# Kernel tuning notes

Measured on AMD Instinct MI355X. Metric: run time of the kernel, lower is better.

## Reference

```python
"""Hybrid decoder block with parallel head groups: an S5 diagonal state-space group and a gated DeltaNet group.

Inputs:
  x : (BATCH, SEQ, D_MODEL) float32 residual stream
  p : (DEPTH, BATCH, SEQ, PLE_DIM) float32 per-layer input embeddings
  plus all learned parameters (stacked over DEPTH).
Output:
  (BATCH, SEQ, D_MODEL) float32, after the final RMSNorm.

Per layer: h += W_out [S5(u_s) * silu(z_s) ; GDN(q,k,v) * silu(z_d)] with all branch inputs taken
from one combined input projection of RMSNorm(h); then h += sigmoid(h W_g) * RMSNorm(p[i] W_p).
"""
import math
import jax, jax.numpy as jnp
from jax import lax

D_MODEL = 1024
BATCH = 16
SEQ = 2048
DEPTH = 1

D_MIX = D_MODEL
D_SSM = D_MIX // 2
D_DN = D_MIX - D_SSM
SSM_GROUP = 16
SSM_GROUPS = D_SSM // SSM_GROUP
SSM_STATE = 64
DN_HEAD_DIM = 128
DN_HEADS = D_DN // DN_HEAD_DIM
DN_CONV = 4
DN_CHUNK = 64
PLE_DIM = 256
NORM_EPS = 1e-6

SPLIT_1 = D_SSM
SPLIT_2 = SPLIT_1 + D_SSM
SPLIT_3 = SPLIT_2 + D_DN
SPLIT_4 = SPLIT_3 + D_DN
SPLIT_5 = SPLIT_4 + D_DN
SPLIT_6 = SPLIT_5 + D_DN
SPLIT_7 = SPLIT_6 + DN_HEADS
D_IN_PROJ = SPLIT_7 + DN_HEADS


def rms_norm(x, g):
    xf = x.astype(jnp.float32)
    y = xf * lax.rsqrt(jnp.mean(xf * xf, axis=-1, keepdims=True) + NORM_EPS)
    return (y * g.astype(jnp.float32)).astype(x.dtype)


def l2_normalize(x):
    return x * lax.rsqrt(jnp.sum(x * x, axis=-1, keepdims=True) + NORM_EPS)


def _complex_linear_combine(earlier, later):
    a1r, a1i, b1r, b1i = earlier
    a2r, a2i, b2r, b2i = later
    ar = a2r * a1r - a2i * a1i
    ai = a2r * a1i + a2i * a1r
    br = a2r * b1r - a2i * b1i + b2r
    bi = a2r * b1i + a2i * b1r + b2i
    return (ar, ai, br, bi)


def s5_branch(u, A_re, A_im, B_re, B_im, C_re, C_im, D, log_dt, w_glu, b_glu):
    """S5 MIMO diagonal SSM per group of 16 channels, ZOH discretisation, then GELU + GLU.
    u: (B, L, D_SSM) -> (B, L, D_SSM) float32"""
    f32 = jnp.float32
    bsz, L, _ = u.shape
    uf = u.astype(f32)
    ug = uf.reshape(bsz, L, SSM_GROUPS, SSM_GROUP)
    dt = jnp.exp(log_dt.astype(f32))[:, None]
    lr = A_re.astype(f32)
    li = A_im.astype(f32)
    mag = jnp.exp(lr * dt)
    ang = li * dt
    ab_r = mag * jnp.cos(ang)
    ab_i = mag * jnp.sin(ang)
    den = lr * lr + li * li
    nr = ab_r - 1.0
    ni = ab_i
    cr = (nr * lr + ni * li) / den
    ci = (ni * lr - nr * li) / den
    Br = B_re.astype(f32)
    Bi = B_im.astype(f32)
    bb_r = cr[..., None] * Br - ci[..., None] * Bi
    bb_i = cr[..., None] * Bi + ci[..., None] * Br
    bu_r = jnp.einsum('gph,blgh->blgp', bb_r, ug)
    bu_i = jnp.einsum('gph,blgh->blgp', bb_i, ug)
    a_r = jnp.broadcast_to(ab_r, (1, L) + ab_r.shape)
    a_i = jnp.broadcast_to(ab_i, (1, L) + ab_i.shape)
    _, _, s_r, s_i = lax.associative_scan(_complex_linear_combine, (a_r, a_i, bu_r, bu_i), axis=1)
    y = (jnp.einsum('ghp,blgp->blgh', C_re.astype(f32), s_r)
         - jnp.einsum('ghp,blgp->blgh', C_im.astype(f32), s_i))
    y = y.reshape(bsz, L, D_SSM) + D.astype(f32) * uf
    y = jax.nn.gelu(y)
    y = y * jax.nn.sigmoid(y @ w_glu.astype(f32) + b_glu.astype(f32))
    return y


def causal_depthwise_conv(x, w):
    K, C = w.shape
    return lax.conv_general_dilated(x, w[:, None, :], window_strides=(1,), padding=((K - 1, 0),),
                                    dimension_numbers=('NWC', 'WIO', 'NWC'), feature_group_count=C)


def chunk_gated_delta_rule(q, k, v, g, beta):
    """q,k: (B,L,H,Dk) (q pre-scaled), v: (B,L,H,Dv), g: log decay (B,L,H), beta: (B,L,H).
    Recurrence S_t = exp(g_t) S_{t-1} (I - beta_t k_t k_t^T) + beta_t k_t v_t^T, o_t = S_t^T q_t."""
    f32 = jnp.float32
    bsz, L, H, Dk = q.shape
    Dv = v.shape[-1]
    C = DN_CHUNK
    N = L // C

    def to_chunks(t):
        return t.reshape(bsz, N, C, H, -1).transpose(0, 1, 3, 2, 4)

    q, k, v = to_chunks(q), to_chunks(k), to_chunks(v)
    g = g.reshape(bsz, N, C, H).transpose(0, 1, 3, 2)
    beta = beta.reshape(bsz, N, C, H).transpose(0, 1, 3, 2)
    g = jnp.cumsum(g, axis=-1)
    causal = jnp.tril(jnp.ones((C, C), dtype=bool))
    strict = jnp.tril(jnp.ones((C, C), dtype=bool), k=-1)
    diff = g[..., :, None] - g[..., None, :]
    decay = jnp.where(causal, jnp.exp(jnp.where(causal, diff, 0.0)), 0.0)
    k_beta = k * beta[..., None]
    v_beta = v * beta[..., None]
    lower = jnp.where(strict, jnp.einsum('bnhid,bnhjd->bnhij', k_beta, k) * decay, 0.0)
    tri = lower + jnp.eye(C, dtype=f32)
    rhs = jnp.concatenate([v_beta, k_beta * jnp.exp(g)[..., None]], axis=-1)
    sol = lax.linalg.triangular_solve(tri, rhs, left_side=True, lower=True, unit_diagonal=True)
    u = sol[..., :Dv]
    w = sol[..., Dv:]
    attn_intra = jnp.where(causal, jnp.einsum('bnhid,bnhjd->bnhij', q, k) * decay, 0.0)

    def step(S, inp):
        q_c, k_c, u_c, w_c, g_c, a_c = inp
        v_new = u_c - jnp.einsum('bhck,bhkv->bhcv', w_c, S)
        o = (jnp.einsum('bhck,bhkv->bhcv', q_c * jnp.exp(g_c)[..., None], S)
             + jnp.einsum('bhij,bhjv->bhiv', a_c, v_new))
        g_last = g_c[..., -1]
        k_dec = k_c * jnp.exp(g_last[..., None] - g_c)[..., None]
        S = S * jnp.exp(g_last)[..., None, None] + jnp.einsum('bhck,bhcv->bhkv', k_dec, v_new)
        return S, o

    xs = tuple(jnp.moveaxis(t, 1, 0) for t in (q, k, u, w, g, attn_intra))
    S0 = jnp.zeros((bsz, H, Dk, Dv), dtype=f32)
    _, o = lax.scan(step, S0, xs)
    o = jnp.moveaxis(o, 0, 1).transpose(0, 1, 3, 2, 4).reshape(bsz, L, H, Dv)
    return o


def gated_deltanet_branch(q, k, v, z, b_raw, a_raw, conv_w, A_log, dt_bias, norm_g):
    """Gated DeltaNet head group. q,k,v,z: (B,L,D_DN); b_raw,a_raw: (B,L,DN_HEADS) -> (B,L,D_DN)"""
    f32 = jnp.float32
    bsz, L, _ = q.shape
    qkv = jnp.concatenate([q, k, v], axis=-1).astype(f32)
    qkv = jax.nn.silu(causal_depthwise_conv(qkv, conv_w.astype(f32)))
    q, k, v = jnp.split(qkv, [D_DN, 2 * D_DN], axis=-1)
    q = l2_normalize(q.reshape(bsz, L, DN_HEADS, DN_HEAD_DIM)) * (DN_HEAD_DIM ** -0.5)
    k = l2_normalize(k.reshape(bsz, L, DN_HEADS, DN_HEAD_DIM))
    v = v.reshape(bsz, L, DN_HEADS, DN_HEAD_DIM)
    beta = jax.nn.sigmoid(b_raw.astype(f32))
    g = -jnp.exp(A_log.astype(f32)) * jax.nn.softplus(a_raw.astype(f32) + dt_bias.astype(f32))
    o = chunk_gated_delta_rule(q, k, v, g, beta)
    zf = z.astype(f32).reshape(bsz, L, DN_HEADS, DN_HEAD_DIM)
    o = rms_norm(o, norm_g) * jax.nn.silu(zf)
    return o.reshape(bsz, L, D_DN)


def setup_inputs(seed: int = 0) -> dict:
    key = jax.random.key(seed)
    ks = jax.random.split(key, 24)
    f32 = jnp.float32
    nrm = lambda k, s, sc: jax.random.normal(k, s, f32) * sc
    x = jax.random.normal(ks[0], (BATCH, SEQ, D_MODEL), f32)
    p = jax.random.normal(ks[1], (DEPTH, BATCH, SEQ, PLE_DIM), f32)
    norm_mix_g = 1.0 + nrm(ks[2], (DEPTH, D_MODEL), 0.02)
    w_in = nrm(ks[3], (DEPTH, D_MODEL, D_IN_PROJ), D_MODEL ** -0.5)
    n_idx = jnp.arange(SSM_STATE, dtype=f32)
    ssm_A_re = -0.5 + nrm(ks[4], (DEPTH, SSM_GROUPS, SSM_STATE), 0.01)
    ssm_A_im = math.pi * n_idx + nrm(ks[5], (DEPTH, SSM_GROUPS, SSM_STATE), 0.01)
    ssm_B_re = nrm(ks[6], (DEPTH, SSM_GROUPS, SSM_STATE, SSM_GROUP), (2 * SSM_GROUP) ** -0.5)
    ssm_B_im = nrm(ks[7], (DEPTH, SSM_GROUPS, SSM_STATE, SSM_GROUP), (2 * SSM_GROUP) ** -0.5)
    ssm_C_re = nrm(ks[8], (DEPTH, SSM_GROUPS, SSM_GROUP, SSM_STATE), SSM_STATE ** -0.5)
    ssm_C_im = nrm(ks[9], (DEPTH, SSM_GROUPS, SSM_GROUP, SSM_STATE), SSM_STATE ** -0.5)
    ssm_D = nrm(ks[10], (DEPTH, D_SSM), 1.0)
    ssm_log_dt = jax.random.uniform(ks[11], (DEPTH, SSM_GROUPS), f32, math.log(1e-3), math.log(1e-1))
    ssm_w_glu = nrm(ks[12], (DEPTH, D_SSM, D_SSM), D_SSM ** -0.5)
    ssm_b_glu = nrm(ks[13], (DEPTH, D_SSM), 0.01)
    dn_conv_w = nrm(ks[14], (DEPTH, DN_CONV, 3 * D_DN), DN_CONV ** -0.5)
    dn_A_log = jnp.log(jax.random.uniform(ks[15], (DEPTH, DN_HEADS), f32, 1.0, 16.0))
    dt0 = jnp.exp(jax.random.uniform(ks[16], (DEPTH, DN_HEADS), f32, math.log(1e-3), math.log(1e-1)))
    dn_dt_bias = dt0 + jnp.log(-jnp.expm1(-dt0))
    dn_norm_g = 1.0 + nrm(ks[17], (DEPTH, DN_HEAD_DIM), 0.02)
    w_out = nrm(ks[18], (DEPTH, D_MIX, D_MODEL), D_MIX ** -0.5)
    w_ple_proj = nrm(ks[19], (DEPTH, PLE_DIM, D_MODEL), PLE_DIM ** -0.5)
    ple_norm_g = 1.0 + nrm(ks[20], (DEPTH, D_MODEL), 0.02)
    w_ple_gate = nrm(ks[21], (DEPTH, D_MODEL, D_MODEL), D_MODEL ** -0.5)
    final_norm_g = 1.0 + nrm(ks[22], (D_MODEL,), 0.02)
    return {"x": x, "p": p, "norm_mix_g": norm_mix_g, "w_in": w_in,
            "ssm_A_re": ssm_A_re, "ssm_A_im": ssm_A_im, "ssm_B_re": ssm_B_re, "ssm_B_im": ssm_B_im,
            "ssm_C_re": ssm_C_re, "ssm_C_im": ssm_C_im, "ssm_D": ssm_D, "ssm_log_dt": ssm_log_dt,
            "ssm_w_glu": ssm_w_glu, "ssm_b_glu": ssm_b_glu,
            "dn_conv_w": dn_conv_w, "dn_A_log": dn_A_log, "dn_dt_bias": dn_dt_bias, "dn_norm_g": dn_norm_g,
            "w_out": w_out, "w_ple_proj": w_ple_proj, "ple_norm_g": ple_norm_g, "w_ple_gate": w_ple_gate,
            "final_norm_g": final_norm_g}


def reference(x, p, norm_mix_g, w_in, ssm_A_re, ssm_A_im, ssm_B_re, ssm_B_im, ssm_C_re, ssm_C_im,
              ssm_D, ssm_log_dt, ssm_w_glu, ssm_b_glu, dn_conv_w, dn_A_log, dn_dt_bias, dn_norm_g,
              w_out, w_ple_proj, ple_norm_g, w_ple_gate, final_norm_g):
    h = x
    for i in range(DEPTH):
        a = rms_norm(h, norm_mix_g[i])
        proj = a @ w_in[i]
        u_s, z_s, q, k, v, z_d, b_raw, a_raw = jnp.split(
            proj, [SPLIT_1, SPLIT_2, SPLIT_3, SPLIT_4, SPLIT_5, SPLIT_6, SPLIT_7], axis=-1)
        y_s = s5_branch(u_s, ssm_A_re[i], ssm_A_im[i], ssm_B_re[i], ssm_B_im[i], ssm_C_re[i],
                        ssm_C_im[i], ssm_D[i], ssm_log_dt[i], ssm_w_glu[i], ssm_b_glu[i])
        y_s = y_s * jax.nn.silu(z_s.astype(jnp.float32))
        y_d = gated_deltanet_branch(q, k, v, z_d, b_raw, a_raw, dn_conv_w[i], dn_A_log[i],
                                    dn_dt_bias[i], dn_norm_g[i])
        mix = jnp.concatenate([y_s, y_d], axis=-1).astype(h.dtype) @ w_out[i]
        h = h + mix
        e = rms_norm(p[i] @ w_ple_proj[i], ple_norm_g[i])
        h = h + jax.nn.sigmoid(h @ w_ple_gate[i]) * e
    return rms_norm(h, final_norm_g)
```

## Files before the change

kernel.hip:

```cpp
#include <hip/hip_runtime.h>
#include <hip/hip_cooperative_groups.h>
#include <cstdio>
namespace cg = cooperative_groups;

#ifndef REP0
#define REP0 1
#endif
#ifndef REP1
#define REP1 1
#endif
#ifndef REP2
#define REP2 1
#endif
#ifndef REP3
#define REP3 1
#endif
#ifndef REP4
#define REP4 1
#endif
#ifndef MULTI_LAUNCH
#define MULTI_LAUNCH 0
#endif

typedef _Float16 h16;
typedef __attribute__((ext_vector_type(8))) _Float16 h16x8;
typedef __attribute__((ext_vector_type(4))) _Float16 h16x4;
typedef __attribute__((ext_vector_type(4))) float f32x4;
typedef __attribute__((ext_vector_type(2))) float v2f;

#define MFMA(a, b, c) __builtin_amdgcn_mfma_f32_16x16x32_f16((a), (b), (c), 0, 0, 0)

constexpr int T_TOK = 32768;
constexpr int SEQ = 2048;
constexpr int NPH = 8;
constexpr int LDP = 3072;
constexpr int SMEM_BYTES = 72704;

constexpr size_t SZ_WIN = (size_t)3200 * 1024 * 2;
constexpr size_t SZ_WGLU = (size_t)512 * 512 * 2;
constexpr size_t SZ_WOUT = (size_t)1024 * 1024 * 2;
constexpr size_t SZ_WPP = (size_t)1024 * 256 * 2;
constexpr size_t SZ_WGATE = (size_t)1024 * 1024 * 2;
constexpr size_t OFF_WIN = 0;
constexpr size_t OFF_WGLU = OFF_WIN + SZ_WIN;
constexpr size_t OFF_WOUT = OFF_WGLU + SZ_WGLU;
constexpr size_t OFF_WPP = OFF_WOUT + SZ_WOUT;
constexpr size_t OFF_WGATE = OFF_WPP + SZ_WPP;
constexpr size_t OFF_PB = OFF_WGATE + SZ_WGATE;
constexpr size_t OFF_PROJ = OFF_PB + (size_t)T_TOK * 256 * 2;
constexpr size_t OFF_AB = OFF_PROJ + (size_t)T_TOK * LDP * 2;
constexpr size_t OFF_KTAB = OFF_AB + (size_t)T_TOK * 8 * 4;
constexpr size_t OFF_ETAB = OFF_KTAB + (size_t)32 * 33 * 256 * 2;
constexpr size_t OFF_FTAB = OFF_ETAB + (size_t)32 * 128 * 512 * 2;
constexpr size_t OFF_ALPOW = OFF_FTAB + (size_t)32 * 512 * 128 * 2;
constexpr size_t OFF_DL = OFF_ALPOW + (size_t)32 * 64 * 2 * 4;
constexpr size_t OFF_EPART = OFF_DL + (size_t)2048 * 4;
constexpr size_t OFF_OPART = OFF_EPART + (size_t)T_TOK * 16 * 4;
constexpr size_t OFF_MIXIN = OFF_OPART + (size_t)T_TOK * 16 * 4;
constexpr size_t OFF_WP = OFF_MIXIN + (size_t)T_TOK * 1024 * 2;
constexpr size_t OFF_QGP = OFF_WP + (size_t)2048 * 64 * 128 * 2;
constexpr size_t OFF_KDT = OFF_QGP + (size_t)2048 * 64 * 128 * 2;
constexpr size_t OFF_UT = OFF_KDT + (size_t)2048 * 128 * 64 * 2;
constexpr size_t OFF_ATP = OFF_UT + (size_t)2048 * 128 * 64 * 2;
constexpr size_t OFF_EH = OFF_ATP + (size_t)2048 * 64 * 64 * 2;
constexpr size_t OFF_BAR = OFF_EH + (size_t)T_TOK * 1024 * 2;
constexpr size_t WS_END = OFF_BAR + 16384;
constexpr size_t OFF_CTR = OFF_BAR + 15360;
constexpr size_t OUT_OFF_A0 = 0;
constexpr size_t OUT_OFF_SF = 0;
constexpr size_t OUT_OFF_YPRE = (size_t)T_TOK * 1024 * 2;
constexpr size_t OUT_OFF_ZT = OUT_OFF_YPRE + (size_t)T_TOK * 512 * 2;

struct Params {
  const float* in[23];
  float* out;
  unsigned char* ws;
  int ph_lo, ph_hi;
};

enum { I_X = 0, I_P, I_NMG, I_WIN, I_ARE, I_AIM, I_BRE, I_BIM, I_CRE, I_CIM, I_D, I_LOGDT, I_WGLU, I_BGLU,
       I_CONVW, I_ALOG, I_DTB, I_DNG, I_WOUT, I_WPP, I_PLEG, I_WGATE, I_FING };

__device__ __forceinline__ float wave_sum(float v) {
#pragma unroll
  for (int o = 32; o > 0; o >>= 1) v += __shfl_xor(v, o);
  return v;
}
__device__ __forceinline__ float sum16(float v) {
  v += __shfl_xor(v, 1); v += __shfl_xor(v, 2); v += __shfl_xor(v, 4); v += __shfl_xor(v, 8);
  return v;
}
__device__ __forceinline__ float sigmoidf_(float x) { return __builtin_amdgcn_rcpf(1.f + __expf(-x)); }
__device__ __forceinline__ float siluf_(float x) { return x * __builtin_amdgcn_rcpf(1.f + __expf(-x)); }
__device__ __forceinline__ float gelu_tanh(float y) {
  float z = 0.7978845608028654f * (y + 0.044715f * y * y * y);
  return y * __builtin_amdgcn_rcpf(1.f + __expf(-2.f * z));
}
__device__ __forceinline__ h16x8 pack8(f32x4 lo, f32x4 hi) {
  h16x8 r;
  r[0] = (h16)lo[0]; r[1] = (h16)lo[1]; r[2] = (h16)lo[2]; r[3] = (h16)lo[3];
  r[4] = (h16)hi[0]; r[5] = (h16)hi[1]; r[6] = (h16)hi[2]; r[7] = (h16)hi[3];
  return r;
}
__device__ __forceinline__ int perm_pos(int n) { return (n & ~31) + (((n & 15) >> 2) << 3) + (((n >> 4) & 1) << 2) + (n & 3); }
__device__ __forceinline__ int perm_inv(int pos) {
  int q5 = pos & 31, qq = q5 >> 3, jj = q5 & 7;
  return (pos & ~31) + (jj < 4 ? 4 * qq + jj : 16 + 4 * qq + (jj - 4));
}

__device__ void transpose_w(const float* __restrict__ W, int K, int N, int Npad, h16* __restrict__ WT, int t, float* tile) {
  const int ntn = Npad / 64;
  const int kt = t / ntn, nt = t % ntn, k0 = kt * 64, n0 = nt * 64;
  const int tx = threadIdx.x & 63, ty = threadIdx.x >> 6;
  for (int r = 0; r < 16; ++r) {
    int k = ty * 16 + r, n = n0 + tx;
    tile[k * 65 + tx] = (n < N) ? W[(size_t)(k0 + k) * N + n] : 0.f;
  }
  __syncthreads();
  for (int r = 0; r < 16; ++r) {
    int n = ty * 16 + r;
    WT[(size_t)(n0 + n) * K + k0 + tx] = (h16)tile[tx * 65 + n];
  }
  __syncthreads();
}

__device__ void ssm_table_item(const Params& p, int g, int d, float* lds) {
  float2* sAp = (float2*)lds;
  float2* sW = sAp + 64;
  const int tid = threadIdx.x;
  h16* KTAB = (h16*)(p.ws + OFF_KTAB);
  h16* ETAB = (h16*)(p.ws + OFF_ETAB);
  h16* FTAB = (h16*)(p.ws + OFF_FTAB);
  float* ALPOW = (float*)(p.ws + OFF_ALPOW);
  float* sBr = lds + 256; float* sBi = sBr + 1024; float* sCr = sBi + 1024; float* sCi = sCr + 16 * 65;
  {
    const float4 vbr = ((const float4*)(p.in[I_BRE] + g * 1024))[tid], vbi = ((const float4*)(p.in[I_BIM] + g * 1024))[tid];
    const float4 vcr = ((const float4*)(p.in[I_CRE] + g * 1024))[tid], vci = ((const float4*)(p.in[I_CIM] + g * 1024))[tid];
    *(float4*)(sBr + tid * 4) = vbr; *(float4*)(sBi + tid * 4) = vbi;
    const int ch = (tid * 4) >> 6, cp = (tid * 4) & 63;
    sCr[ch * 65 + cp] = vcr.x; sCr[ch * 65 + cp + 1] = vcr.y; sCr[ch * 65 + cp + 2] = vcr.z; sCr[ch * 65 + cp + 3] = vcr.w;
    sCi[ch * 65 + cp] = vci.x; sCi[ch * 65 + cp + 1] = vci.y; sCi[ch * 65 + cp + 2] = vci.z; sCi[ch * 65 + cp + 3] = vci.w;
  }
  if (tid < 64) {
    const int pp = tid;
    float lr = p.in[I_ARE][g * 64 + pp], li = p.in[I_AIM][g * 64 + pp], dt = expf(p.in[I_LOGDT][g]);
    float mag = expf(lr * dt), ang = li * dt;
    float abr = mag * cosf(ang), abi = mag * sinf(ang);
    float nr = abr - 1.f, ni = abi, den = lr * lr + li * li;
    float cr = (nr * lr + ni * li) / den, ci = (ni * lr - nr * li) / den;
    float apr = 1.f, api = 0.f;
    for (int k = 0; k < d; ++k) { float t0 = apr * abr - api * abi; api = apr * abi + api * abr; apr = t0; }
    sAp[pp] = make_float2(apr, api);
    sW[pp] = make_float2(apr * cr - api * ci, apr * ci + api * cr);
    if (d == 32) { ALPOW[(g * 64 + pp) * 2] = apr; ALPOW[(g * 64 + pp) * 2 + 1] = api; }
  }
  __syncthreads();
  if (d < 32) {
    {
      const int h = tid >> 4, hp = tid & 15;
      float acc = 0.f;
#pragma unroll 8
      for (int pp = 0; pp < 64; ++pp) {
        float2 W = sW[pp];
        float br = sBr[pp * 16 + hp], bi = sBi[pp * 16 + hp];
        float wbr = W.x * br - W.y * bi, wbi = W.x * bi + W.y * br;
        float cr = sCr[h * 65 + pp], ci = sCi[h * 65 + pp];
        acc += cr * wbr - ci * wbi;
      }
      KTAB[(size_t)(g * 33 + d + 1) * 256 + h * 16 + hp] = (h16)acc;
      if (d == 0) KTAB[(size_t)(g * 33) * 256 + tid] = (h16)0.f;
    }
    {
      const int i = 31 - d;
#pragma unroll
      for (int r = 0; r < 4; ++r) {
        int idx = tid + 256 * r, pp = idx >> 4, hp = idx & 15;
        float2 W = sW[pp];
        float br = sBr[pp * 16 + hp], bi = sBi[pp * 16 + hp];
        float wbr = W.x * br - W.y * bi, wbi = W.x * bi + W.y * br;
        ETAB[((size_t)g * 128 + pp) * 512 + i * 16 + hp] = (h16)wbr;
        ETAB[((size_t)g * 128 + 64 + pp) * 512 + i * 16 + hp] = (h16)wbi;
      }
    }
  }
  if (d >= 1) {
    const int j = d - 1;
#pragma unroll
    for (int r = 0; r < 4; ++r) {
      int idx = tid + 256 * r, h = idx >> 6, pp = idx & 63;
      float2 Ap = sAp[pp];
      float cr = sCr[h * 65 + pp], ci = sCi[h * 65 + pp];
      float re = cr * Ap.x - ci * Ap.y, im = cr * Ap.y + ci * Ap.x;
      FTAB[((size_t)g * 512 + j * 16 + h) * 128 + pp] = (h16)re;
      FTAB[((size_t)g * 512 + j * 16 + h) * 128 + 64 + pp] = (h16)(-im);
    }
  }
  __syncthreads();
}

__device__ void phase0(const Params& p, unsigned char* smem) {
  const int bid = blockIdx.x, nb = gridDim.x, tid = threadIdx.x, wid = tid >> 6, lane = tid & 63;
  float* tile = (float*)smem;
  for (int t = bid; t < 1440; t += nb) {
    if (t < 800) transpose_w(p.in[I_WIN], 1024, 3080, 3200, (h16*)(p.ws + OFF_WIN), t, tile);
    else if (t < 864) transpose_w(p.in[I_WGLU], 512, 512, 512, (h16*)(p.ws + OFF_WGLU), t - 800, tile);
    else if (t < 1120) transpose_w(p.in[I_WOUT], 1024, 1024, 1024, (h16*)(p.ws + OFF_WOUT), t - 864, tile);
    else if (t < 1184) transpose_w(p.in[I_WPP], 256, 1024, 1024, (h16*)(p.ws + OFF_WPP), t - 1120, tile);
    else transpose_w(p.in[I_WGATE], 1024, 1024, 1024, (h16*)(p.ws + OFF_WGATE), t - 1184, tile);
  }
  for (int it = bid; it < 32 * 33; it += nb) ssm_table_item(p, it / 33, it % 33, (float*)smem);
  {
    h16* A0 = (h16*)((unsigned char*)p.out + OUT_OFF_A0);
    const float* x = p.in[I_X];
    const float4* g4 = (const float4*)p.in[I_NMG];
    for (int row = bid * 4 + wid; row < T_TOK; row += nb * 4) {
      const float4* xr = (const float4*)(x + (size_t)row * 1024);
      float4 v[4];
      float ss = 0.f;
#pragma unroll
      for (int i = 0; i < 4; ++i) {
        v[i] = xr[lane + i * 64];
        ss += v[i].x * v[i].x + v[i].y * v[i].y + v[i].z * v[i].z + v[i].w * v[i].w;
      }
      ss = wave_sum(ss);
      float rstd = rsqrtf(ss * (1.f / 1024.f) + 1e-6f);
#pragma unroll
      for (int i = 0; i < 4; ++i) {
        float4 g = g4[lane + i * 64];
        h16x4 o;
        o[0] = (h16)(v[i].x * rstd * g.x); o[1] = (h16)(v[i].y * rstd * g.y);
        o[2] = (h16)(v[i].z * rstd * g.z); o[3] = (h16)(v[i].w * rstd * g.w);
        *(h16x4*)(A0 + (size_t)row * 1024 + (lane + i * 64) * 4) = o;
      }
    }
  }
  {
    h16* PB = (h16*)(p.ws + OFF_PB);
    const float4* p4 = (const float4*)p.in[I_P];
    const size_t n4 = (size_t)T_TOK * 256 / 4;
    for (size_t i = (size_t)bid * 256 + tid; i < n4; i += (size_t)nb * 256) {
      float4 v = p4[i];
      h16x4 o;
      o[0] = (h16)v.x; o[1] = (h16)v.y; o[2] = (h16)v.z; o[3] = (h16)v.w;
      *(h16x4*)(PB + i * 4) = o;
    }
  }
}

enum { EPI_PROJ = 0, EPI_GLU, EPI_PLE, EPI_OUT, EPI_GATE };

template <int EPI>
__device__ __forceinline__ void gemm_tile(const Params& p, const h16* __restrict__ A, int lda, const h16* __restrict__ Bt, int ldb,
                                          int K, int brow, int bcol, unsigned char* smem) {
  const int tid = threadIdx.x, wid = tid >> 6, lane = tid & 63, wr = wid >> 1, wc = wid & 1, fr = lane & 15, fq = lane >> 4;
  f32x4 acc[4][4];
#pragma unroll
  for (int m = 0; m < 4; ++m)
#pragma unroll
    for (int n = 0; n < 4; ++n) acc[m][n] = f32x4{0.f, 0.f, 0.f, 0.f};
  const int nk = K / 64;
  const h16* ga[4]; const h16* gb[4];
#pragma unroll
  for (int i = 0; i < 4; ++i) {
    const int L = tid + 256 * i, row = L >> 3, cs = (L & 7) ^ (row & 7);
    ga[i] = A + (size_t)(brow + row) * lda + cs * 8;
    gb[i] = Bt + (size_t)(bcol + row) * ldb + cs * 8;
  }
#define GEMM_STAGE(t_, buf_) do { \
    unsigned char* sa_ = smem + (buf_) * 32768 + tid * 16; \
    _Pragma("unroll") for (int i_ = 0; i_ < 4; ++i_) { \
      __builtin_amdgcn_global_load_lds((const unsigned*)(ga[i_] + (t_) * 64), (unsigned*)(sa_ + i_ * 4096), 16, 0, 0); \
      __builtin_amdgcn_global_load_lds((const unsigned*)(gb[i_] + (t_) * 64), (unsigned*)(sa_ + 16384 + i_ * 4096), 16, 0, 0); \
    } \
  } while (0)
  GEMM_STAGE(0, 0);
  for (int t = 0; t < nk; ++t) {
    asm volatile("s_waitcnt vmcnt(0)" ::: "memory");
    __syncthreads();
    if (t + 1 < nk) GEMM_STAGE(t + 1, (t + 1) & 1);
    const unsigned char* SA = smem + (t & 1) * 32768;
    const unsigned char* SB = SA + 16384;
#pragma unroll
    for (int kk = 0; kk < 2; ++kk) {
      h16x8 af[4], bf[4];
      const int pos = ((kk * 4 + fq) ^ (fr & 7)) << 4;
#pragma unroll
      for (int m = 0; m < 4; ++m) {
        af[m] = *(const h16x8*)(SA + (wr * 64 + m * 16 + fr) * 128 + pos);
        bf[m] = *(const h16x8*)(SB + (wc * 64 + m * 16 + fr) * 128 + pos);
      }
#pragma unroll
      for (int m = 0; m < 4; ++m)
#pragma unroll
        for (int n = 0; n < 4; ++n) acc[m][n] = MFMA(af[m], bf[n], acc[m][n]);
    }
  }
#undef GEMM_STAGE
  __syncthreads();
  float* CT = (float*)smem;
#pragma unroll
  for (int m = 0; m < 4; ++m)
#pragma unroll
    for (int n = 0; n < 4; ++n)
#pragma unroll
      for (int j = 0; j < 4; ++j) CT[(wr * 64 + m * 16 + fq * 4 + j) * 132 + wc * 64 + n * 16 + fr] = acc[m][n][j];
  __syncthreads();
  const int c4 = tid & 31;
#pragma unroll 2
  for (int it = 0; it < 16; ++it) {
    const int rl = it * 8 + (tid >> 5);
    const size_t row = (size_t)brow + rl;
    const int col = bcol + c4 * 4;
    const float4 v = *(const float4*)(CT + rl * 132 + c4 * 4);
    if constexpr (EPI == EPI_PROJ) {
      if (bcol < 3072) {
        h16x4 o; o[0] = (h16)v.x; o[1] = (h16)v.y; o[2] = (h16)v.z; o[3] = (h16)v.w;
        *(h16x4*)((h16*)(p.ws + OFF_PROJ) + row * LDP + col) = o;
      } else if (c4 < 2) {
        *(float4*)((float*)(p.ws + OFF_AB) + row * 8 + c4 * 4) = v;
      }
    } else if constexpr (EPI == EPI_GLU) {
      const h16x4 y = *(const h16x4*)((const h16*)((unsigned char*)p.out + OUT_OFF_YPRE) + row * 512 + col);
      const h16x4 z = *(const h16x4*)((const h16*)(p.ws + OFF_PROJ) + row * LDP + 512 + col);
      const float4 bb = *(const float4*)(p.in[I_BGLU] + col);
      h16x4 o;
      o[0] = (h16)((float)y[0] * sigmoidf_(v.x + bb.x) * siluf_((float)z[0]));
      o[1] = (h16)((float)y[1] * sigmoidf_(v.y + bb.y) * siluf_((float)z[1]));
      o[2] = (h16)((float)y[2] * sigmoidf_(v.z + bb.z) * siluf_((float)z[2]));
      o[3] = (h16)((float)y[3] * sigmoidf_(v.w + bb.w) * siluf_((float)z[3]));
      *(h16x4*)((h16*)(p.ws + OFF_MIXIN) + row * 1024 + col) = o;
    } else if constexpr (EPI == EPI_PLE) {
      h16x4 o; o[0] = (h16)v.x; o[1] = (h16)v.y; o[2] = (h16)v.z; o[3] = (h16)v.w;
      *(h16x4*)((h16*)(p.ws + OFF_EH) + row * 1024 + col) = o;
      float s = v.x * v.x + v.y * v.y + v.z * v.z + v.w * v.w;
      s = sum16(s); s += __shfl_xor(s, 16);
      if (c4 == 0) ((float*)(p.ws + OFF_EPART))[row * 8 + (bcol >> 7)] = s;
    } else if constexpr (EPI == EPI_OUT) {
      const float4 xv = *(const float4*)(p.in[I_X] + row * 1024 + col);
      float4 hv; hv.x = xv.x + v.x; hv.y = xv.y + v.y; hv.z = xv.z + v.z; hv.w = xv.w + v.w;
      h16x4 o; o[0] = (h16)hv.x; o[1] = (h16)hv.y; o[2] = (h16)hv.z; o[3] = (h16)hv.w;
      *(h16x4*)((h16*)(p.ws + OFF_PROJ) + row * 1024 + col) = o;
    } else if constexpr (EPI == EPI_GATE) {
      const float4 e0 = *(const float4*)((const float*)(p.ws + OFF_EPART) + row * 8);
      const float4 e1 = *(const float4*)((const float*)(p.ws + OFF_EPART) + row * 8 + 4);
      const float rs = rsqrtf((e0.x + e0.y + e0.z + e0.w + e1.x + e1.y + e1.z + e1.w) * (1.f / 1024.f) + 1e-6f);
      const h16x4 eh = *(const h16x4*)((const h16*)(p.ws + OFF_EH) + row * 1024 + col);
      const float4 pg = *(const float4*)(p.in[I_PLEG] + col);
      const h16x4 hb = *(const h16x4*)((const h16*)(p.ws + OFF_PROJ) + row * 1024 + col);
      float4 hv;
      hv.x = (float)hb[0] + sigmoidf_(v.x) * ((float)eh[0] * rs * pg.x);
      hv.y = (float)hb[1] + sigmoidf_(v.y) * ((float)eh[1] * rs * pg.y);
      hv.z = (float)hb[2] + sigmoidf_(v.z) * ((float)eh[2] * rs * pg.z);
      hv.w = (float)hb[3] + sigmoidf_(v.w) * ((float)eh[3] * rs * pg.w);
      {
        h16x4 o; o[0] = (h16)hv.x; o[1] = (h16)hv.y; o[2] = (h16)hv.z; o[3] = (h16)hv.w;
        *(h16x4*)((h16*)(p.ws + OFF_MIXIN) + row * 1024 + col) = o;
      }
      float s = hv.x * hv.x + hv.y * hv.y + hv.z * hv.z + hv.w * hv.w;
      s = sum16(s); s += __shfl_xor(s, 16);
      if (c4 == 0) ((float*)(p.ws + OFF_OPART))[row * 8 + (bcol >> 7)] = s;
    }
  }
  __syncthreads();
}

__device__ void ssm_item(const Params& p, int b, int g, unsigned char* smem) {
  float* LOCAL = (float*)smem;
  h16* SPREV = (h16*)(smem + 33792);
  h16* KT = (h16*)(smem + 51200);
  int tid_ = threadIdx.x;
  asm volatile("" : "+v"(tid_));
  const int tid = tid_, w = tid >> 6, lane = tid & 63, fr = lane & 15, fq = lane >> 4;
  const h16* PROJ = (const h16*)(p.ws + OFF_PROJ);
  const h16* Eg = (const h16*)(p.ws + OFF_ETAB) + (size_t)g * 128 * 512;
  const h16* Kg = (const h16*)(p.ws + OFF_KTAB) + (size_t)g * 33 * 256;
  const h16* Fg = (const h16*)(p.ws + OFF_FTAB) + (size_t)g * 512 * 128;
  const float* ALPOW = (const float*)(p.ws + OFF_ALPOW);
  h16* YPRE = (h16*)((unsigned char*)p.out + OUT_OFF_YPRE);
  const int nchunk = w * 16 + fr;
  const size_t tok0 = (size_t)b * SEQ + (size_t)nchunk * 32;
  for (int idx = tid; idx < 33 * 256 / 8; idx += 256) *(h16x8*)(KT + idx * 8) = *(const h16x8*)(Kg + idx * 8);
  h16x8 uf[16];
#pragma unroll
  for (int ks = 0; ks < 16; ++ks) {
    const int i = 2 * ks + (fq >> 1);
    uf[ks] = *(const h16x8*)(PROJ + (tok0 + i) * LDP + g * 16 + (fq & 1) * 8);
  }
  {
    h16x8 ea[8];
#pragma unroll
    for (int ks = 0; ks < 8; ++ks) ea[ks] = *(const h16x8*)(Eg + (size_t)fr * 512 + ks * 32 + fq * 8);
    f32x4 acc = {0.f, 0.f, 0.f, 0.f};
#pragma unroll 1
    for (int it = 0; it < 16; ++it) {
      const int mt = it >> 1, hf = it & 1;
      const int itn = it < 15 ? it + 1 : 15;
      h16x8 en[8];
#pragma unroll
      for (int ks = 0; ks < 8; ++ks) en[ks] = *(const h16x8*)(Eg + (size_t)((itn >> 1) * 16 + fr) * 512 + ((itn & 1) * 8 + ks) * 32 + fq * 8);
      if (hf == 0) {
#pragma unroll
        for (int ks = 0; ks < 8; ++ks) acc = MFMA(ea[ks], uf[ks], acc);
      } else {
#pragma unroll
        for (int ks = 0; ks < 8; ++ks) acc = MFMA(ea[ks], uf[8 + ks], acc);
        *(f32x4*)(LOCAL + nchunk * 132 + mt * 16 + fq * 4) = acc;
        acc = f32x4{0.f, 0.f, 0.f, 0.f};
      }
#pragma unroll
      for (int ks = 0; ks < 8; ++ks) ea[ks] = en[ks];
    }
  }
  __syncthreads();
  if (tid < 64) {
    const int pp = tid;
    const float ar = ALPOW[(g * 64 + pp) * 2], ai = ALPOW[(g * 64 + pp) * 2 + 1];
    float sr = 0.f, si = 0.f;
#pragma unroll 4
    for (int c = 0; c < 64; ++c) {
      SPREV[c * 136 + pp] = (h16)sr;
      SPREV[c * 136 + 64 + pp] = (h16)si;
      float lr = LOCAL[c * 132 + pp], li = LOCAL[c * 132 + 64 + pp];
      float nr = ar * sr - ai * si + lr;
      float ni = ar * si + ai * sr + li;
      sr = nr; si = ni;
    }
  }
  __syncthreads();
  h16x8 sf[4];
#pragma unroll
  for (int ks = 0; ks < 4; ++ks) sf[ks] = *(const h16x8*)(SPREV + nchunk * 136 + ks * 32 + fq * 8);
  const float4 Dv = *(const float4*)(p.in[I_D] + g * 16 + fq * 4);
  h16x8 fa[4];
#pragma unroll
  for (int ks = 0; ks < 4; ++ks) fa[ks] = *(const h16x8*)(Fg + (size_t)fr * 128 + ks * 32 + fq * 8);
  h16x4 u4 = *(const h16x4*)(PROJ + tok0 * LDP + g * 16 + fq * 4);
#pragma unroll 1
  for (int j = 0; j < 32; ++j) {
    const int jn = j < 31 ? j + 1 : 31;
    h16x8 fn[4];
#pragma unroll
    for (int ks = 0; ks < 4; ++ks) fn[ks] = *(const h16x8*)(Fg + (size_t)(jn * 16 + fr) * 128 + ks * 32 + fq * 8);
    const h16x4 un = *(const h16x4*)(PROJ + (tok0 + jn) * LDP + g * 16 + fq * 4);
    f32x4 acc = {0.f, 0.f, 0.f, 0.f};
#pragma unroll
    for (int ks = 0; ks < 16; ++ks) {
      if (2 * ks <= j) {
        const int dd = j - 2 * ks - (fq >> 1) + 1;
        h16x8 a = *(const h16x8*)(KT + dd * 256 + fr * 16 + (fq & 1) * 8);
        acc = MFMA(a, uf[ks], acc);
      }
    }
#pragma unroll
    for (int ks = 0; ks < 4; ++ks) acc = MFMA(fa[ks], sf[ks], acc);
    const size_t tok = tok0 + j;
    h16x4 o;
    o[0] = (h16)gelu_tanh(acc[0] + Dv.x * (float)u4[0]);
    o[1] = (h16)gelu_tanh(acc[1] + Dv.y * (float)u4[1]);
    o[2] = (h16)gelu_tanh(acc[2] + Dv.z * (float)u4[2]);
    o[3] = (h16)gelu_tanh(acc[3] + Dv.w * (float)u4[3]);
    *(h16x4*)(YPRE + tok * 512 + g * 16 + fq * 4) = o;
#pragma unroll
    for (int ks = 0; ks < 4; ++ks) fa[ks] = fn[ks];
    u4 = un;
  }
  __syncthreads();
}

__device__ void gdn_pre_item(const Params& p, int item, unsigned char* smem) {
  h16* QH = (h16*)smem;
  h16* KH = (h16*)(smem + 17408);
  h16* VH = (h16*)(smem + 34816);
  float* Ld = (float*)(smem + 52224);
  h16* Limg = (h16*)(smem + 56576);
  h16* Dimg = (h16*)(smem + 60672);
  float* sG = (float*)(smem + 69632);
  float* sBeta = (float*)(smem + 69888);
  float* sEG = (float*)(smem + 70144);
  float* sBG = (float*)(smem + 70400);
  float* sEL = (float*)(smem + 70656);
  int tid_ = threadIdx.x;
  asm volatile("" : "+v"(tid_));
  const int tid = tid_, w = tid >> 6, lane = tid & 63, fr = lane & 15, fq = lane >> 4;
  const int c = item & 31, h = (item >> 5) & 3, b = item >> 7;
  const h16* PROJ = (const h16*)(p.ws + OFF_PROJ);
  const float* AB = (const float*)(p.ws + OFF_AB);
  const float* convw = p.in[I_CONVW];
  h16* WPi = (h16*)(p.ws + OFF_WP) + (size_t)item * 64 * 128;
  h16* QGPi = (h16*)(p.ws + OFF_QGP) + (size_t)item * 64 * 128;
  h16* KDTi = (h16*)(p.ws + OFF_KDT) + (size_t)item * 128 * 64;
  h16* UTi = (h16*)(p.ws + OFF_UT) + (size_t)item * 128 * 64;
  h16* ATPi = (h16*)(p.ws + OFF_ATP) + (size_t)item * 64 * 64;
  h16* ZTi = (h16*)((unsigned char*)p.out + OUT_OFF_ZT) + (size_t)item * 128 * 64;
  float* DL = (float*)(p.ws + OFF_DL);
  {
    const h16x8 z8 = {(h16)0.f, (h16)0.f, (h16)0.f, (h16)0.f, (h16)0.f, (h16)0.f, (h16)0.f, (h16)0.f};
    *(h16x8*)(Limg + tid * 8) = z8; *(h16x8*)(Limg + 2048 + tid * 8) = z8;
  }
  {
    const int ch0 = (tid & 15) * 8, t0 = (tid >> 4) * 4;
#pragma unroll 1
    for (int sec = 0; sec < 3; ++sec) {
      const int colbase = 1024 + sec * 512 + h * 128 + ch0;
      h16x8 xr[7];
#pragma unroll
      for (int i = 0; i < 7; ++i) {
        const int ts = c * 64 + t0 - 3 + i;
        h16x8 z8 = {(h16)0.f, (h16)0.f, (h16)0.f, (h16)0.f, (h16)0.f, (h16)0.f, (h16)0.f, (h16)0.f};
        xr[i] = (ts >= 0) ? *(const h16x8*)(PROJ + ((size_t)b * SEQ + ts) * LDP + colbase) : z8;
      }
      float4 wv[4][2];
#pragma unroll
      for (int jj = 0; jj < 4; ++jj) {
        wv[jj][0] = *(const float4*)(convw + jj * 1536 + sec * 512 + h * 128 + ch0);
        wv[jj][1] = *(const float4*)(convw + jj * 1536 + sec * 512 + h * 128 + ch0 + 4);
      }
      h16* dst = (sec == 0 ? QH : (sec == 1 ? KH : VH));
#pragma unroll
      for (int tt = 0; tt < 4; ++tt) {
        float a[8];
#pragma unroll
        for (int e = 0; e < 8; ++e) a[e] = 0.f;
#pragma unroll
        for (int jj = 0; jj < 4; ++jj) {
          const h16x8 xv = xr[tt + jj];
          a[0] += wv[jj][0].x * (float)xv[0]; a[1] += wv[jj][0].y * (float)xv[1]; a[2] += wv[jj][0].z * (float)xv[2]; a[3] += wv[jj][0].w * (float)xv[3];
          a[4] += wv[jj][1].x * (float)xv[4]; a[5] += wv[jj][1].y * (float)xv[5]; a[6] += wv[jj][1].z * (float)xv[6]; a[7] += wv[jj][1].w * (float)xv[7];
        }
        float ss = 0.f;
#pragma unroll
        for (int e = 0; e < 8; ++e) { a[e] = siluf_(a[e]); ss += a[e] * a[e]; }
        float scale = 1.f;
        if (sec < 2) {
          ss = sum16(ss);
          scale = rsqrtf(ss + 1e-6f) * (sec == 0 ? 0.08838834764831845f : 1.f);
        }
        h16x8 o;
#pragma unroll
        for (int e = 0; e < 8; ++e) o[e] = (h16)(a[e] * scale);
        *(h16x8*)(dst + (t0 + tt) * 136 + ch0) = o;
      }
    }
  }
  if (tid < 64) {
    const size_t tok = (size_t)b * SEQ + c * 64 + tid;
    float braw = AB[tok * 8 + h], araw = AB[tok * 8 + 4 + h];
    float beta = 1.f / (1.f + expf(-braw));
    float xx = araw + p.in[I_DTB][h];
    float sp = xx > 20.f ? xx : log1pf(expf(xx));
    float gg = -expf(p.in[I_ALOG][h]) * sp;
#pragma unroll
    for (int o = 1; o < 64; o <<= 1) {
      float v = __shfl_up(gg, o);
      if (lane >= o) gg += v;
    }
    sG[tid] = gg;
    sBeta[tid] = beta;
    const float eg = expf(gg);
    sEG[tid] = eg;
    sBG[tid] = beta * eg;
    sEL[tid] = expf(__shfl(gg, 63) - gg);
  }
  __syncthreads();
  {
    h16x8 ak[4], aq[4];
#pragma unroll
    for (int ks = 0; ks < 4; ++ks) {
      ak[ks] = *(const h16x8*)(KH + (w * 16 + fr) * 136 + ks * 32 + fq * 8);
      aq[ks] = *(const h16x8*)(QH + (w * 16 + fr) * 136 + ks * 32 + fq * 8);
    }
#pragma unroll
    for (int jt = 0; jt < 4; ++jt) {
      const int j = jt * 16 + fr;
      const int pj = perm_pos(j);
      if (jt <= w) {
        f32x4 kk = {0.f, 0.f, 0.f, 0.f}, qk = {0.f, 0.f, 0.f, 0.f};
#pragma unroll
        for (int ks = 0; ks < 4; ++ks) {
          h16x8 bk = *(const h16x8*)(KH + (jt * 16 + fr) * 136 + ks * 32 + fq * 8);
          kk = MFMA(ak[ks], bk, kk);
          qk = MFMA(aq[ks], bk, qk);
        }
        const float Gj = sG[j];
        f32x4 lt;
#pragma unroll
        for (int r = 0; r < 4; ++r) {
          const int i = w * 16 + 4 * fq + r;
          const float e = (i >= j) ? __expf(sG[i] - Gj) : 0.f;
          lt[r] = (i > j) ? sBeta[i] * kk[r] * e : 0.f;
          ATPi[i * 64 + (((pj >> 3) ^ (i & 7)) << 3) + (pj & 7)] = (h16)(qk[r] * e);
        }
        if (jt == w) {
#pragma unroll
          for (int r = 0; r < 4; ++r) Ld[(w * 16 + 4 * fq + r) * 17 + fr] = lt[r];
        } else {
          const int img = (w == 1) ? 0 : (w == 2 ? 1 : (jt < 2 ? 2 : 3));
#pragma unroll
          for (int r = 0; r < 4; ++r) Limg[img * 512 + (4 * fq + r) * 32 + (fr >> 2) * 8 + (fr & 3) + 4 * (jt & 1)] = (h16)(-lt[r]);
        }
      } else {
#pragma unroll
        for (int r = 0; r < 4; ++r) {
          const int i = w * 16 + 4 * fq + r;
          ATPi[i * 64 + (((pj >> 3) ^ (i & 7)) << 3) + (pj & 7)] = (h16)0.f;
        }
      }
    }
  }
  __syncthreads();
  if (lane < 16) {
    float y[16];
#pragma unroll
    for (int i = 0; i < 16; ++i) {
      float s = (i == lane) ? 1.f : 0.f;
#pragma unroll
      for (int k = 0; k < i; ++k) s -= Ld[(w * 16 + i) * 17 + k] * y[k];
      y[i] = s;
    }
#pragma unroll
    for (int i = 0; i < 16; ++i) Dimg[w * 512 + i * 32 + (lane >> 2) * 8 + (lane & 3)] = (h16)y[i];
  }
  __syncthreads();
  f32x4 xs[4][4];
  {
    const h16* SRC = (w < 2) ? VH : KH;
    const float* scl = (w < 2) ? sBeta : sBG;
    const int cbase = (w & 1) * 64;
    h16x8 dA[4], lA[4];
#pragma unroll
    for (int b4 = 0; b4 < 4; ++b4) {
      dA[b4] = *(const h16x8*)(Dimg + b4 * 512 + fr * 32 + fq * 8);
      lA[b4] = *(const h16x8*)(Limg + b4 * 512 + fr * 32 + fq * 8);
    }
    const f32x4 z4 = {0.f, 0.f, 0.f, 0.f};
#pragma unroll
    for (int nt = 0; nt < 4; ++nt) {
      const int col = cbase + nt * 16 + fr;
      f32x4 rb[4];
#pragma unroll
      for (int b4 = 0; b4 < 4; ++b4)
#pragma unroll
        for (int r = 0; r < 4; ++r) rb[b4][r] = (float)SRC[(b4 * 16 + 4 * fq + r) * 136 + col] * scl[b4 * 16 + 4 * fq + r];
      const f32x4 x0 = MFMA(dA[0], pack8(rb[0], z4), z4);
      const f32x4 a1 = MFMA(lA[0], pack8(x0, z4), rb[1]);
      const f32x4 x1 = MFMA(dA[1], pack8(a1, z4), z4);
      const h16x8 x01 = pack8(x0, x1);
      const f32x4 a2 = MFMA(lA[1], x01, rb[2]);
      const f32x4 x2 = MFMA(dA[2], pack8(a2, z4), z4);
      f32x4 a3 = MFMA(lA[2], x01, rb[3]);
      a3 = MFMA(lA[3], pack8(x2, z4), a3);
      const f32x4 x3 = MFMA(dA[3], pack8(a3, z4), z4);
      xs[nt][0] = x0; xs[nt][1] = x1; xs[nt][2] = x2; xs[nt][3] = x3;
      if (w < 2) {
#pragma unroll
        for (int b4 = 0; b4 < 4; ++b4) {
          h16x4 o; o[0] = (h16)xs[nt][b4][0]; o[1] = (h16)xs[nt][b4][1]; o[2] = (h16)xs[nt][b4][2]; o[3] = (h16)xs[nt][b4][3];
          *(h16x4*)(UTi + (size_t)col * 64 + b4 * 16 + 4 * fq) = o;
        }
      }
    }
  }
  __syncthreads();
  if (w >= 2) {
#pragma unroll
    for (int nt = 0; nt < 4; ++nt) {
      const int pos = perm_pos((w & 1) * 64 + nt * 16 + fr);
#pragma unroll
      for (int b4 = 0; b4 < 4; ++b4)
#pragma unroll
        for (int r = 0; r < 4; ++r) VH[(b4 * 16 + 4 * fq + r) * 136 + pos] = (h16)xs[nt][b4][r];
    }
  }
  __syncthreads();
  for (int rr = 0; rr < 4; ++rr) {
    const int idx = tid + 256 * rr, row = idx >> 4, seg = idx & 15;
    *(h16x8*)(WPi + row * 128 + ((seg ^ (row & 15)) << 3)) = *(const h16x8*)(VH + row * 136 + seg * 8);
  }
  {
    const int dv = tid & 127, th = tid >> 7;
    const float gdv = p.in[I_DNG][dv];
    const h16* zp = PROJ + ((size_t)b * SEQ + c * 64 + th * 32) * LDP + 2560 + h * 128 + dv;
    h16 zv[32];
#pragma unroll
    for (int t = 0; t < 32; ++t) zv[t] = zp[(size_t)t * LDP];
#pragma unroll
    for (int t8 = 0; t8 < 4; ++t8) {
      h16x8 v;
#pragma unroll
      for (int e = 0; e < 8; ++e) v[e] = (h16)(siluf_((float)zv[t8 * 8 + e]) * gdv);
      *(h16x8*)(ZTi + (size_t)dv * 64 + th * 32 + t8 * 8) = v;
    }
  }
#pragma unroll 2
  for (int rr = 0; rr < 4; ++rr) {
    const int idx = tid + 256 * rr, t = idx >> 4, cpos = idx & 15, ks = cpos >> 2, q = cpos & 3;
    const h16x4 lo = *(const h16x4*)(QH + t * 136 + ks * 32 + 4 * q);
    const h16x4 hi = *(const h16x4*)(QH + t * 136 + ks * 32 + 16 + 4 * q);
    const float sc = sEG[t];
    h16x8 o;
#pragma unroll
    for (int e = 0; e < 4; ++e) { o[e] = (h16)((float)lo[e] * sc); o[4 + e] = (h16)((float)hi[e] * sc); }
    *(h16x8*)(QGPi + t * 128 + ((cpos ^ (t & 15)) << 3)) = o;
  }
#pragma unroll 2
  for (int rr = 0; rr < 4; ++rr) {
    const int idx = tid + 256 * rr, dk = idx >> 3, cpos = idx & 7, k2 = cpos >> 2, q = cpos & 3;
    h16x8 o;
#pragma unroll
    for (int e = 0; e < 8; ++e) {
      const int t = k2 * 32 + (e < 4 ? 4 * q + e : 16 + 4 * q + (e - 4));
      o[e] = (h16)((float)KH[t * 136 + dk] * sEL[t]);
    }
    *(h16x8*)(KDTi + dk * 64 + ((cpos ^ (dk & 7)) << 3)) = o;
  }
  const float Glast = sG[63];
  if (tid == 0) DL[item] = expf(Glast);
  __syncthreads();
}

template <int NB>
__device__ __forceinline__ void glds_copy(const h16* __restrict__ g, unsigned char* l) {
#pragma unroll
  for (int i = 0; i < NB / 4096; ++i) {
    const int off = threadIdx.x * 16 + i * 4096;
    __builtin_amdgcn_global_load_lds((const unsigned*)((const unsigned char*)g + off), (unsigned*)(l + off), 16, 0, 0);
  }
}
#define RAW_BARRIER() do { asm volatile("s_waitcnt lgkmcnt(0)" ::: "memory"); __builtin_amdgcn_s_barrier(); asm volatile("" ::: "memory"); } while (0)

__device__ void gdn_chain(const Params& p, int bh, unsigned char* smem) {
  const int tid = threadIdx.x, w = tid >> 6, lane = tid & 63, fr = lane & 15, fq = lane >> 4;
  const float* DL = (const float*)(p.ws + OFF_DL);
  const h16* WPb = (const h16*)(p.ws + OFF_WP) + (size_t)bh * 32 * 64 * 128;
  const h16* KDTb = (const h16*)(p.ws + OFF_KDT) + (size_t)bh * 32 * 128 * 64;
  h16* UTb = (h16*)(p.ws + OFF_UT) + (size_t)bh * 32 * 128 * 64;
  h16* SFb = (h16*)((unsigned char*)p.out + OUT_OFF_SF) + (size_t)bh * 32 * 128 * 128;
  f32x4 S[8][2];
#pragma unroll
  for (int i = 0; i < 8; ++i) { S[i][0] = f32x4{0.f, 0.f, 0.f, 0.f}; S[i][1] = f32x4{0.f, 0.f, 0.f, 0.f}; }
  h16x4 uR[4][2];
  const int uoff = (w * 32 + fr) * 64 + fq * 4;
  glds_copy<16384>(WPb, smem); glds_copy<16384>(KDTb, smem + 16384);
#pragma unroll
  for (int mt = 0; mt < 4; ++mt)
#pragma unroll
    for (int nt = 0; nt < 2; ++nt) uR[mt][nt] = *(const h16x4*)(UTb + uoff + nt * 1024 + mt * 16);
  float dl = DL[bh * 32];
  asm volatile("s_waitcnt vmcnt(0)" ::: "memory");
  RAW_BARRIER();
  for (int c = 0; c < 32; ++c) {
    const int cn = (c + 1 < 32) ? c + 1 : 31;
    const unsigned char* LW = smem + (c & 1) * 32768;
    const unsigned char* LK = LW + 16384;
    unsigned char* LWn = smem + ((c + 1) & 1) * 32768;
    f32x4 uf[4][2];
#pragma unroll
    for (int mt = 0; mt < 4; ++mt)
#pragma unroll
      for (int nt = 0; nt < 2; ++nt)
#pragma unroll
        for (int r = 0; r < 4; ++r) uf[mt][nt][r] = (float)uR[mt][nt][r];
    const float dlc = dl;
    asm volatile("" ::: "memory");
    h16x8 sfr[4][2];
#pragma unroll
    for (int ks = 0; ks < 4; ++ks) { sfr[ks][0] = pack8(S[2 * ks][0], S[2 * ks + 1][0]); sfr[ks][1] = pack8(S[2 * ks][1], S[2 * ks + 1][1]); }
#pragma unroll
    for (int ks = 0; ks < 4; ++ks)
// ... 341 lines not shown
```

Before: 1.052 ms.

## Stream S5 E/F tables through LDS ring buffers with async global-to-LDS loads

```diff
diff --git a/kernel.hip b/kernel.hip
--- a/kernel.hip
+++ b/kernel.hip
@@ -167,6 +167,7 @@
         float cr = sCr[h * 65 + pp], ci = sCi[h * 65 + pp];
         acc += cr * wbr - ci * wbi;
       }
+      if (d == 0 && h == hp) acc += p.in[I_D][g * 16 + h];
       KTAB[(size_t)(g * 33 + d + 1) * 256 + h * 16 + hp] = (h16)acc;
       if (d == 0) KTAB[(size_t)(g * 33) * 256 + tid] = (h16)0.f;
     }
@@ -368,6 +369,8 @@
   float* LOCAL = (float*)smem;
   h16* SPREV = (h16*)(smem + 33792);
   h16* KT = (h16*)(smem + 51200);
+  unsigned char* ERING = smem + 33792;
+  unsigned char* FRING = smem;
   int tid_ = threadIdx.x;
   asm volatile("" : "+v"(tid_));
   const int tid = tid_, w = tid >> 6, lane = tid & 63, fr = lane & 15, fq = lane >> 4;
@@ -379,39 +382,47 @@
   h16* YPRE = (h16*)((unsigned char*)p.out + OUT_OFF_YPRE);
   const int nchunk = w * 16 + fr;
   const size_t tok0 = (size_t)b * SEQ + (size_t)nchunk * 32;
-  for (int idx = tid; idx < 33 * 256 / 8; idx += 256) *(h16x8*)(KT + idx * 8) = *(const h16x8*)(Kg + idx * 8);
   h16x8 uf[16];
 #pragma unroll
   for (int ks = 0; ks < 16; ++ks) {
     const int i = 2 * ks + (fq >> 1);
     uf[ks] = *(const h16x8*)(PROJ + (tok0 + i) * LDP + g * 16 + (fq & 1) * 8);
   }
-  {
-    h16x8 ea[8];
-#pragma unroll
-    for (int ks = 0; ks < 8; ++ks) ea[ks] = *(const h16x8*)(Eg + (size_t)fr * 512 + ks * 32 + fq * 8);
+#pragma unroll
+  for (int ks = 0; ks < 16; ++ks) asm volatile("" : "+v"(uf[ks]));
+  const h16* esrc[2];
+#pragma unroll
+  for (int i = 0; i < 2; ++i) { const int L = tid + 256 * i, row = L >> 5, cp = L & 31; esrc[i] = Eg + (size_t)row * 512 + ((cp ^ row) << 3); }
+#define E_STAGE(it_) do { \
+    _Pragma("unroll") for (int i_ = 0; i_ < 2; ++i_) \
+      __builtin_amdgcn_global_load_lds((const unsigned*)(esrc[i_] + (size_t)((it_) >> 1) * 16 * 512 + ((it_) & 1) * 256), \
+                                       (unsigned*)(ERING + ((it_) & 3) * 8192 + (tid + 256 * i_) * 16), 16, 0, 0); } while (0)
+  E_STAGE(0); E_STAGE(1); E_STAGE(2);
+#pragma unroll 1
+  for (int mt = 0; mt < 8; ++mt) {
     f32x4 acc = {0.f, 0.f, 0.f, 0.f};
-#pragma unroll 1
-    for (int it = 0; it < 16; ++it) {
-      const int mt = it >> 1, hf = it & 1;
-      const int itn = it < 15 ? it + 1 : 15;
-      h16x8 en[8];
-#pragma unroll
-      for (int ks = 0; ks < 8; ++ks) en[ks] = *(const h16x8*)(Eg + (size_t)((itn >> 1) * 16 + fr) * 512 + ((itn & 1) * 8 + ks) * 32 + fq * 8);
-      if (hf == 0) {
-#pragma unroll
-        for (int ks = 0; ks < 8; ++ks) acc = MFMA(ea[ks], uf[ks], acc);
-      } else {
-#pragma unroll
-        for (int ks = 0; ks < 8; ++ks) acc = MFMA(ea[ks], uf[8 + ks], acc);
-        *(f32x4*)(LOCAL + nchunk * 132 + mt * 16 + fq * 4) = acc;
-        acc = f32x4{0.f, 0.f, 0.f, 0.f};
-      }
-#pragma unroll
-      for (int ks = 0; ks < 8; ++ks) ea[ks] = en[ks];
-    }
-  }
-  __syncthreads();
+#pragma unroll
+    for (int hf = 0; hf < 2; ++hf) {
+      const int it = mt * 2 + hf;
+      if (it <= 13) asm volatile("s_waitcnt vmcnt(4)" ::: "memory");
+      else if (it == 14) asm volatile("s_waitcnt vmcnt(2)" ::: "memory");
+      else asm volatile("s_waitcnt vmcnt(0)" ::: "memory");
+      asm volatile("s_waitcnt lgkmcnt(0)" ::: "memory");
+      __builtin_amdgcn_s_barrier();
+      asm volatile("" ::: "memory");
+      if (it + 3 < 16) E_STAGE(it + 3);
+      const unsigned char* slot = ERING + (it & 3) * 8192 + fr * 512;
+#pragma unroll
+      for (int ks = 0; ks < 8; ++ks) {
+        h16x8 a = *(const h16x8*)(slot + (((ks * 4 + fq) ^ fr) << 4));
+        acc = MFMA(a, uf[hf * 8 + ks], acc);
+      }
+    }
+    *(f32x4*)(LOCAL + nchunk * 132 + mt * 16 + fq * 4) = acc;
+  }
+#undef E_STAGE
+  __syncthreads();
+  for (int idx = tid; idx < 33 * 256 / 8; idx += 256) *(h16x8*)(KT + idx * 8) = *(const h16x8*)(Kg + idx * 8);
   if (tid < 64) {
     const int pp = tid;
     const float ar = ALPOW[(g * 64 + pp) * 2], ai = ALPOW[(g * 64 + pp) * 2 + 1];
@@ -426,44 +437,51 @@
       sr = nr; si = ni;
     }
   }
+  asm volatile("s_waitcnt vmcnt(0)" ::: "memory");
   __syncthreads();
   h16x8 sf[4];
 #pragma unroll
   for (int ks = 0; ks < 4; ++ks) sf[ks] = *(const h16x8*)(SPREV + nchunk * 136 + ks * 32 + fq * 8);
-  const float4 Dv = *(const float4*)(p.in[I_D] + g * 16 + fq * 4);
-  h16x8 fa[4];
-#pragma unroll
-  for (int ks = 0; ks < 4; ++ks) fa[ks] = *(const h16x8*)(Fg + (size_t)fr * 128 + ks * 32 + fq * 8);
-  h16x4 u4 = *(const h16x4*)(PROJ + tok0 * LDP + g * 16 + fq * 4);
+  const h16* fsrc = Fg + (size_t)(tid >> 4) * 128 + (((tid & 15) ^ (tid >> 4)) << 3);
+#define F_STAGE(j_) __builtin_amdgcn_global_load_lds((const unsigned*)(fsrc + (size_t)((j_) < 31 ? (j_) : 31) * 16 * 128), \
+                                                     (unsigned*)(FRING + ((j_) & 7) * 4096 + tid * 16), 16, 0, 0)
+  F_STAGE(0); F_STAGE(1); F_STAGE(2);
 #pragma unroll 1
   for (int j = 0; j < 32; ++j) {
-    const int jn = j < 31 ? j + 1 : 31;
-    h16x8 fn[4];
-#pragma unroll
-    for (int ks = 0; ks < 4; ++ks) fn[ks] = *(const h16x8*)(Fg + (size_t)(jn * 16 + fr) * 128 + ks * 32 + fq * 8);
-    const h16x4 un = *(const h16x4*)(PROJ + (tok0 + jn) * LDP + g * 16 + fq * 4);
-    f32x4 acc = {0.f, 0.f, 0.f, 0.f};
+    if (j == 0) asm volatile("s_waitcnt vmcnt(2)" ::: "memory");
+    else if (j == 1) asm volatile("s_waitcnt vmcnt(3)" ::: "memory");
+    else if (j == 2) asm volatile("s_waitcnt vmcnt(4)" ::: "memory");
+    else asm volatile("s_waitcnt vmcnt(5)" ::: "memory");
+    asm volatile("s_waitcnt lgkmcnt(0)" ::: "memory");
+    __builtin_amdgcn_s_barrier();
+    asm volatile("" ::: "memory");
+    F_STAGE(j + 3);
+    asm volatile("" ::: "memory");
+    f32x4 acc = {0.f, 0.f, 0.f, 0.f}, acc2 = {0.f, 0.f, 0.f, 0.f};
 #pragma unroll
     for (int ks = 0; ks < 16; ++ks) {
       if (2 * ks <= j) {
         const int dd = j - 2 * ks - (fq >> 1) + 1;
         h16x8 a = *(const h16x8*)(KT + dd * 256 + fr * 16 + (fq & 1) * 8);
-        acc = MFMA(a, uf[ks], acc);
-      }
-    }
-#pragma unroll
-    for (int ks = 0; ks < 4; ++ks) acc = MFMA(fa[ks], sf[ks], acc);
-    const size_t tok = tok0 + j;
+        if (ks & 1) acc2 = MFMA(a, uf[ks], acc2); else acc = MFMA(a, uf[ks], acc);
+      }
+    }
+    const unsigned char* slot = FRING + (j & 7) * 4096 + fr * 256;
+#pragma unroll
+    for (int ks = 0; ks < 4; ++ks) {
+      h16x8 a = *(const h16x8*)(slot + (((ks * 4 + fq) ^ fr) << 4));
+      if (ks & 1) acc2 = MFMA(a, sf[ks], acc2); else acc = MFMA(a, sf[ks], acc);
+    }
     h16x4 o;
-    o[0] = (h16)gelu_tanh(acc[0] + Dv.x * (float)u4[0]);
-    o[1] = (h16)gelu_tanh(acc[1] + Dv.y * (float)u4[1]);
-    o[2] = (h16)gelu_tanh(acc[2] + Dv.z * (float)u4[2]);
-    o[3] = (h16)gelu_tanh(acc[3] + Dv.w * (float)u4[3]);
-    *(h16x4*)(YPRE + tok * 512 + g * 16 + fq * 4) = o;
-#pragma unroll
-    for (int ks = 0; ks < 4; ++ks) fa[ks] = fn[ks];
-    u4 = un;
-  }
+    o[0] = (h16)gelu_tanh(acc[0] + acc2[0]);
+    o[1] = (h16)gelu_tanh(acc[1] + acc2[1]);
+    o[2] = (h16)gelu_tanh(acc[2] + acc2[2]);
+    o[3] = (h16)gelu_tanh(acc[3] + acc2[3]);
+    *(h16x4*)(YPRE + (tok0 + j) * 512 + g * 16 + fq * 4) = o;
+    asm volatile("" ::: "memory");
+  }
+#undef F_STAGE
+  asm volatile("s_waitcnt vmcnt(0)" ::: "memory");
   __syncthreads();
 }
 
```

After: 1.031 ms. 1.02x faster.
